# Kernel optimization log

Measured on AMD Instinct MI355X. Metric: run time of the kernel, lower is better.

## Reference

```python
"""Hybrid decoder layer (Hymba-style parallel head groups).

One trunk layer:
  h  = RMSNorm(x)
  z  = h @ W_in  (one combined projection; columns split between the two mixers)
  A  = causal sliding-window GQA (window 128) with ALiBi bias and per-head sinks
  R  = RWKV-7 time mixing (token-shift lerp, data-dependent decay, generalised delta-rule state)
  x  = x + concat([A, R]) @ W_out
  x  = x + relu(RMSNorm(x) @ W_up)^2 @ W_down
Then a final RMSNorm.

Inputs: x (BATCH, SEQ, D_MODEL) float32 plus per-layer parameters stacked on a leading DEPTH axis.
Output: (BATCH, SEQ, D_MODEL).
"""
import jax, jax.numpy as jnp
from jax import lax

D_MODEL = 1024
BATCH = 16
SEQ = 4096
DEPTH = 1

HEAD_DIM = 64
N_ATTN_HEADS = 8
N_KV_HEADS = 2
GQA_GROUP = N_ATTN_HEADS // N_KV_HEADS
ATTN_WIDTH = N_ATTN_HEADS * HEAD_DIM
KV_WIDTH = N_KV_HEADS * HEAD_DIM
N_RWKV_HEADS = 8
RWKV_WIDTH = N_RWKV_HEADS * HEAD_DIM
MIX_WIDTH = ATTN_WIDTH + RWKV_WIDTH
WINDOW = 128
BLOCK = 128
DECAY_LORA = 64
ICLR_LORA = 64
GATE_LORA = 128
RWKV_SHIFT_WIDTH = 3 * RWKV_WIDTH + DECAY_LORA + ICLR_LORA + GATE_LORA
IN_WIDTH = ATTN_WIDTH + 2 * KV_WIDTH + RWKV_SHIFT_WIDTH
D_FF = 4 * D_MODEL
RMS_EPS = 1e-6
GN_EPS = 64e-5
L2_EPS = 1e-12
NEG_INF = -1e30


def rms_norm(x, g):
    xf = x.astype(jnp.float32)
    y = xf * lax.rsqrt(jnp.mean(xf * xf, axis=-1, keepdims=True) + RMS_EPS)
    return (y * g.astype(jnp.float32)).astype(x.dtype)


def alibi_slopes():
    h = jnp.arange(1, N_ATTN_HEADS + 1, dtype=jnp.float32)
    return jnp.exp2(-8.0 * h / N_ATTN_HEADS)


def sliding_window_attention(q, k, v, sinks):
    B, T = q.shape[0], q.shape[1]
    nb = T // BLOCK
    qb = q.reshape(B, nb, BLOCK, N_KV_HEADS, GQA_GROUP, HEAD_DIM)

    def band(t):
        tp = jnp.pad(t, ((0, 0), (BLOCK, 0), (0, 0), (0, 0)))
        tp = tp.reshape(B, nb + 1, BLOCK, N_KV_HEADS, HEAD_DIM)
        return jnp.concatenate([tp[:, :-1], tp[:, 1:]], axis=2)

    kb, vb = band(k), band(v)
    s = jnp.einsum('bnqkgd,bnskd->bnkgqs', qb, kb).astype(jnp.float32) * (HEAD_DIM ** -0.5)
    qi = jnp.arange(BLOCK)[:, None]
    kj = jnp.arange(2 * BLOCK)[None, :]
    dist = qi - kj + BLOCK
    bias = -alibi_slopes().reshape(N_KV_HEADS, GQA_GROUP, 1, 1) * dist.astype(jnp.float32)
    key_pos = jnp.arange(nb)[:, None] * BLOCK + jnp.arange(2 * BLOCK)[None, :] - BLOCK
    valid = ((dist >= 0) & (dist < WINDOW))[None] & (key_pos >= 0)[:, None, :]
    s = jnp.where(valid[None, :, None, None], s + bias, NEG_INF)
    sink = sinks.astype(jnp.float32).reshape(1, 1, N_KV_HEADS, GQA_GROUP, 1, 1)
    m = jnp.maximum(jnp.max(s, axis=-1, keepdims=True), sink)
    e = jnp.exp(s - m)
    p = e / (jnp.sum(e, axis=-1, keepdims=True) + jnp.exp(sink - m))
    o = jnp.einsum('bnkgqs,bnskd->bnqkgd', p.astype(vb.dtype), vb)
    return o.reshape(B, T, ATTN_WIDTH)


def rwkv7_recurrence(r, w, k, v, a, b):
    B, _, H, N = r.shape

    def step(S, inp):
        rt, wt, kt, vt, at, bt = inp
        sa = jnp.einsum('bhij,bhj->bhi', S, at)
        S = S * wt[:, :, None, :] + sa[..., None] * bt[:, :, None, :] + vt[..., None] * kt[:, :, None, :]
        return S, jnp.einsum('bhij,bhj->bhi', S, rt)

    xs = tuple(jnp.moveaxis(t, 1, 0) for t in (r, w, k, v, a, b))
    S0 = jnp.zeros((B, H, N, N), jnp.float32)
    _, y = lax.scan(step, S0, xs)
    return jnp.moveaxis(y, 0, 1)


def rwkv7_time_mix(xr, xk, xv, xw, xa, xg, w0, w2, a0, a2, g2, k_k, k_a, r_k, ln_w, ln_b):
    out_dtype = xr.dtype
    f = lambda t: t.astype(jnp.float32)
    xr, xk, xv, xw, xa, xg = f(xr), f(xk), f(xv), f(xw), f(xa), f(xg)
    B, T, _ = xr.shape
    heads = lambda t: t.reshape(B, T, N_RWKV_HEADS, HEAD_DIM)
    w_log = -jax.nn.softplus(-(f(w0) + jnp.tanh(xw) @ f(w2))) - 0.5
    decay = jnp.exp(-jnp.exp(w_log))
    a = jax.nn.sigmoid(f(a0) + xa @ f(a2))
    g = jax.nn.sigmoid(xg) @ f(g2)
    kk = heads(xk * f(k_k))
    kk = kk / jnp.maximum(jnp.sqrt(jnp.sum(kk * kk, axis=-1, keepdims=True)), L2_EPS)
    k = xk * (1.0 + (a - 1.0) * f(k_a))
    r_h, k_h, v_h, a_h = heads(xr), heads(k), heads(xv), heads(a)
    y = rwkv7_recurrence(r_h, heads(decay), k_h, v_h, -kk, kk * a_h)
    mu = jnp.mean(y, axis=-1, keepdims=True)
    var = jnp.mean(jnp.square(y - mu), axis=-1, keepdims=True)
    y = ((y - mu) * lax.rsqrt(var + GN_EPS)).reshape(B, T, RWKV_WIDTH) * f(ln_w) + f(ln_b)
    bonus = jnp.sum(r_h * k_h * f(r_k).reshape(N_RWKV_HEADS, HEAD_DIM), axis=-1, keepdims=True) * v_h
    y = (y + bonus.reshape(B, T, RWKV_WIDTH)) * g
    return y.astype(out_dtype)


def setup_inputs(seed: int = 0) -> dict:
    key = jax.random.key(seed)
    ks = jax.random.split(key, 20)
    f32 = jnp.float32
    L = DEPTH

    def nrm(k, shape, scale):
        return jax.random.normal(k, shape, f32) * scale

    return {
        'x': nrm(ks[0], (BATCH, SEQ, D_MODEL), 1.0),
        'attn_norm_g': 1.0 + nrm(ks[1], (L, D_MODEL), 0.02),
        'w_in': nrm(ks[2], (L, D_MODEL, IN_WIDTH), D_MODEL ** -0.5),
        'attn_sinks': nrm(ks[3], (L, N_ATTN_HEADS), 1.0),
        'rwkv_mu': jax.random.uniform(ks[4], (L, RWKV_SHIFT_WIDTH), f32),
        'w0': jax.random.uniform(ks[5], (L, RWKV_WIDTH), f32, -4.0, 0.0),
        'w2': nrm(ks[6], (L, DECAY_LORA, RWKV_WIDTH), 0.5 * DECAY_LORA ** -0.5),
        'a0': nrm(ks[7], (L, RWKV_WIDTH), 0.1),
        'a2': nrm(ks[8], (L, ICLR_LORA, RWKV_WIDTH), ICLR_LORA ** -0.5),
        'g2': nrm(ks[9], (L, GATE_LORA, RWKV_WIDTH), GATE_LORA ** -0.5),
        'k_k': 0.85 + nrm(ks[10], (L, RWKV_WIDTH), 0.02),
        'k_a': 1.0 + nrm(ks[11], (L, RWKV_WIDTH), 0.02),
        'r_k': nrm(ks[12], (L, RWKV_WIDTH), 0.1),
        'ln_x_w': 1.0 + nrm(ks[13], (L, RWKV_WIDTH), 0.02),
        'ln_x_b': nrm(ks[14], (L, RWKV_WIDTH), 0.02),
        'w_out': nrm(ks[15], (L, MIX_WIDTH, D_MODEL), MIX_WIDTH ** -0.5),
        'mlp_norm_g': 1.0 + nrm(ks[16], (L, D_MODEL), 0.02),
        'w_up': nrm(ks[17], (L, D_MODEL, D_FF), D_MODEL ** -0.5),
        'w_down': nrm(ks[18], (L, D_FF, D_MODEL), D_FF ** -0.5),
        'final_norm_g': 1.0 + nrm(ks[19], (D_MODEL,), 0.02),
    }


def reference(x, attn_norm_g, w_in, attn_sinks, rwkv_mu, w0, w2, a0, a2, g2, k_k, k_a, r_k,
              ln_x_w, ln_x_b, w_out, mlp_norm_g, w_up, w_down, final_norm_g):
    B, T, _ = x.shape
    c1 = ATTN_WIDTH
    c2 = c1 + KV_WIDTH
    c3 = c2 + KV_WIDTH
    r1 = RWKV_WIDTH
    r2 = 2 * RWKV_WIDTH
    r3 = 3 * RWKV_WIDTH
    r4 = r3 + DECAY_LORA
    r5 = r4 + ICLR_LORA
    for l in range(DEPTH):
        h = rms_norm(x, attn_norm_g[l])
        z = h @ w_in[l]
        q = z[..., :c1].reshape(B, T, N_ATTN_HEADS, HEAD_DIM)
        ka = z[..., c1:c2].reshape(B, T, N_KV_HEADS, HEAD_DIM)
        va = z[..., c2:c3].reshape(B, T, N_KV_HEADS, HEAD_DIM)
        attn_out = sliding_window_attention(q, ka, va, attn_sinks[l])
        zr = z[..., c3:]
        zr_prev = jnp.pad(zr, ((0, 0), (1, 0), (0, 0)))[:, :-1]
        zs = zr + (zr_prev - zr) * rwkv_mu[l]
        rwkv_out = rwkv7_time_mix(zs[..., :r1], zs[..., r1:r2], zs[..., r2:r3],
                                  zs[..., r3:r4], zs[..., r4:r5], zs[..., r5:],
                                  w0[l], w2[l], a0[l], a2[l], g2[l], k_k[l], k_a[l], r_k[l],
                                  ln_x_w[l], ln_x_b[l])
        x = x + jnp.concatenate([attn_out, rwkv_out], axis=-1) @ w_out[l]
        h = rms_norm(x, mlp_norm_g[l])
        x = x + jnp.square(jax.nn.relu(h @ w_up[l])) @ w_down[l]
    return rms_norm(x, final_norm_g)
```

## Files before the change

kernel.hip:

```cpp
#include <hip/hip_runtime.h>
#include <hip/hip_cooperative_groups.h>
#include <cstdio>
#include <cstdint>
namespace cg = cooperative_groups;
namespace pg8 {
#define PG8_LAS __attribute__((address_space(3)))
typedef unsigned short bf16_t;
typedef short bf16x8 __attribute__((ext_vector_type(8)));
typedef float f32x4 __attribute__((ext_vector_type(4)));
typedef unsigned u32x4 __attribute__((ext_vector_type(4)));
constexpr int BM = 256, BK = 64, HALF = 128, HTB = HALF * BK * 2  , STAGE_BYTES = 8 * HTB, NXCD = 8, WGM = 8;

__host__ __device__ __forceinline__ int lds_byte(int r, int c) { const int st = (r >> 4) * 2 + (c >> 5), rr = r & 15, cc = c & 31, ob = rr * 64 + cc * 2; return st * 1024 + (ob ^ (((ob >> 9) & 1) << 5)); }
__host__ __device__ __forceinline__ void stage_rc(int b, int& R, int& C) { const int st = b / 1024, sb = b % 1024, swz = sb ^ (((sb >> 9) & 1) << 5); R = (st >> 1) * 16 + swz / 64; C = (st & 1) * 32 + (swz % 64) / 2; }
__host__ __device__ __forceinline__ int perm32(int rho) { const int n = rho >> 4, i = rho & 15; return 8 * (i >> 2) + 4 * n + (i & 3); }

struct Unit { int pm, pn; };
struct Gemm { const bf16_t* A; const bf16_t* Bt; int M, N, K; };

struct StaticOrder {
    int nM, nN, nwg, G, c;
    __host__ __device__ void init(int M, int N, int G_, int c_) { nM = M / BM; nN = N / BM; nwg = nM * nN; G = G_; c = c_; }
    __host__ __device__ bool next(int i, Unit& u) const {
        const long L = (long)i * G + c; if (L >= nwg) return false;
// ... 313 lines not shown
            xb_add(&bar[XB_XGEN(b.x)], 1u);
            asm volatile("s_waitcnt vmcnt(0)" ::: "memory");
        } else {
            XB_SPIN(xb_ld(&bar[XB_XGEN(b.x)]) == gen, bar);
            __builtin_amdgcn_fence(__ATOMIC_ACQUIRE, "agent");
            asm volatile("s_waitcnt vmcnt(0)" ::: "memory");
        }
    }
    __syncthreads();
}

__device__ __forceinline__ void team_barrier(unsigned* cnt, unsigned np) {
    VM_WAIT(); __syncthreads();
    if (threadIdx.x == 0) {
        __builtin_amdgcn_fence(__ATOMIC_RELEASE, "agent"); VM_WAIT();
        __hip_atomic_fetch_add(cnt, 1u, __ATOMIC_RELAXED, __HIP_MEMORY_SCOPE_AGENT);
        unsigned sp = 0;
        while (__hip_atomic_load(cnt, __ATOMIC_RELAXED, __HIP_MEMORY_SCOPE_AGENT) < np) { __builtin_amdgcn_s_sleep(2); if (++sp > (1u << 22)) break; }
        __builtin_amdgcn_fence(__ATOMIC_ACQUIRE, "agent"); VM_WAIT();
    }
    __syncthreads();
}
__device__ __forceinline__ void p0_transpose_item(const float* W, int K, int N, bf16* WT, LAS float* scr, int item, int lane) {
    const int nblk = N / 32, kb = item / nblk, nb = item % nblk, k0 = 64 * kb, n0 = 32 * nb;
#pragma unroll 8
    for (int i = 0; i < 32; ++i) { const int kk = 2 * i + (lane >> 5); scr[kk * 33 + (lane & 31)] = W[(size_t)(k0 + kk) * N + n0 + (lane & 31)]; }
    LDS_WAIT(); asm volatile("" ::: "memory");
    const int c = lane & 7;
#pragma unroll
    for (int j = 0; j < 4; ++j) { const int n = (lane >> 3) + 8 * j; const LAS float* s = scr + (8 * c) * 33 + n;
        v4u o; o.x = pk2(s[0 * 33], s[1 * 33]); o.y = pk2(s[2 * 33], s[3 * 33]); o.z = pk2(s[4 * 33], s[5 * 33]); o.w = pk2(s[6 * 33], s[7 * 33]);
        *(GAS v4u*)(WT + (size_t)(n0 + n) * K + k0 + 8 * c) = o; }
    LDS_WAIT(); asm volatile("" ::: "memory");
}
template <int NR> __device__ __forceinline__ void rms_rows_to_bf16(const float* x0, size_t xstride, const float* g, bf16* o0, size_t ostride, int lane) {
    const GAS f32x4* gr = (const GAS f32x4*)g + lane;
    f32x4 v[NR][4]; float s[NR];
#pragma unroll
    for (int r = 0; r < NR; ++r) { const GAS f32x4* xr = (const GAS f32x4*)(x0 + r * xstride) + lane;
#pragma unroll
        for (int j = 0; j < 4; ++j) v[r][j] = xr[64 * j]; }
#pragma unroll
    for (int r = 0; r < NR; ++r) { float a = 0.f;
#pragma unroll
        for (int j = 0; j < 4; ++j) a += (v[r][j].x * v[r][j].x + v[r][j].y * v[r][j].y) + (v[r][j].z * v[r][j].z + v[r][j].w * v[r][j].w);
        s[r] = a; }
#pragma unroll
    for (int r = 0; r < NR; ++r) { const float rstd = __builtin_amdgcn_rsqf(wsum(s[r]) * (1.f / D) + RMS_EPS);
        GAS unsigned long long* o8 = (GAS unsigned long long*)(o0 + r * ostride) + lane;
#pragma unroll
        for (int j = 0; j < 4; ++j) { const f32x4 gg = gr[64 * j]; o8[64 * j] = (unsigned long long)pk2(v[r][j].x * rstd * gg.x, v[r][j].y * rstd * gg.y) | ((unsigned long long)pk2(v[r][j].z * rstd * gg.z, v[r][j].w * rstd * gg.w) << 32); } }
}
template <int NR> __device__ __forceinline__ void rms_rows_inplace(float* x0, size_t xstride, const float* g, int lane) {
    const GAS f32x4* gr = (const GAS f32x4*)g + lane;
    f32x4 v[NR][4]; float s[NR];
#pragma unroll
    for (int r = 0; r < NR; ++r) { const GAS f32x4* xr = (const GAS f32x4*)(x0 + r * xstride) + lane;
#pragma unroll
        for (int j = 0; j < 4; ++j) v[r][j] = xr[64 * j]; }
#pragma unroll
    for (int r = 0; r < NR; ++r) { float a = 0.f;
#pragma unroll
        for (int j = 0; j < 4; ++j) a += (v[r][j].x * v[r][j].x + v[r][j].y * v[r][j].y) + (v[r][j].z * v[r][j].z + v[r][j].w * v[r][j].w);
        s[r] = a; }
#pragma unroll
    for (int r = 0; r < NR; ++r) { const float rstd = __builtin_amdgcn_rsqf(wsum(s[r]) * (1.f / D) + RMS_EPS);
        GAS f32x4* xr = (GAS f32x4*)(x0 + r * xstride) + lane;
#pragma unroll
        for (int j = 0; j < 4; ++j) { const f32x4 gg = gr[64 * j]; xr[64 * j] = v[r][j] * rstd * gg; } }
}

__device__ __forceinline__ void lora_in_row(const bf16* Z, const float* mu, bf16* AL, int m, int lane) {
    const int c = 4 * lane;
    const v2u zc = *(const GAS v2u*)(Z + (size_t)m * INW + 2304 + c);
    const bool hasp = (m % T) != 0;
    const v2u zp = *(const GAS v2u*)(Z + (size_t)(hasp ? m - 1 : m) * INW + 2304 + c);
    const float fac = hasp ? 1.f : 0.f;
    const f32x4 mv = *(const GAS f32x4*)(mu + 1536 + c);
    float z[4] = {bflo(zc.x), bfhi(zc.x), bflo(zc.y), bfhi(zc.y)}, p[4] = {bflo(zp.x) * fac, bfhi(zp.x) * fac, bflo(zp.y) * fac, bfhi(zp.y) * fac}, o[4];
#pragma unroll
    for (int j = 0; j < 4; ++j) { const float v = z[j] + (p[j] - z[j]) * mv[j];
        o[j] = (c < 64) ? (1.f - 2.f / (1.f + __expf(2.f * v))) : ((c < 128) ? v : sigmoidf_(v)); }
    v2u w; w.x = pk2(o[0], o[1]); w.y = pk2(o[2], o[3]);
    *(GAS v2u*)(AL + (size_t)m * KLORA + c) = w;
}

constexpr int AT_KSTR = 144, AT_VSTR = 520, AT_VOFF = 256 * AT_KSTR;
__device__ __forceinline__ int crow(int r, int hi) { return (r & 3) + 8 * (r >> 2) + 4 * hi; }
__device__ __forceinline__ void attn_unit(LAS unsigned char* lds, const bf16* Z, bf16* MIX, const float* sinks, int b, int nb, int kvh) {
    const int tid = threadIdx.x, wid = __builtin_amdgcn_readfirstlane(tid >> 6), lane = tid & 63;
    __syncthreads();
#pragma unroll
    for (int i = 0; i < 4; ++i) {
        const int chunk = tid + 512 * i, key = chunk >> 3, c8 = chunk & 7, kpos = nb * 128 - 128 + key;
        v4u kv = (v4u){0u, 0u, 0u, 0u}, vv = (v4u){0u, 0u, 0u, 0u};
        if (kpos >= 0) { const bf16* zr = Z + (size_t)(b * T + kpos) * INW + 512 + kvh * 64 + c8 * 8; kv = *(const GAS v4u*)zr; vv = *(const GAS v4u*)(zr + 128); }
        *(LAS v4u*)(lds + key * AT_KSTR + c8 * 16) = kv;
        LAS unsigned short* vt = (LAS unsigned short*)(lds + AT_VOFF + (c8 * 8) * AT_VSTR + key * 2);
#pragma unroll
        for (int e = 0; e < 4; ++e) { vt[(2 * e) * (AT_VSTR / 2)] = (unsigned short)(vv[e] & 0xffffu); vt[(2 * e + 1) * (AT_VSTR / 2)] = (unsigned short)(vv[e] >> 16); }
    }
    __syncthreads();
    const int g = wid >> 1, hq = kvh * 4 + g, qhalf = wid & 1, q = lane & 31, hh = lane >> 5;
    const float slope = exp2f(-(float)(hq + 1)), sink = sinks[hq];
    for (int qt = 0; qt < 2; ++qt) {
        const int q0 = qhalf * 64 + qt * 32, qi = q0 + q, kt0 = q0 >> 5; const size_t m = (size_t)b * T + nb * 128 + qi;
        bf16x8 qf[4];
#pragma unroll
        for (int s = 0; s < 4; ++s) qf[s] = *(const GAS bf16x8*)(Z + m * INW + hq * 64 + 16 * s + 8 * hh);
        f32x16 sc[5];
#pragma unroll
        for (int i = 0; i < 5; ++i) {
#pragma unroll
            for (int r = 0; r < 16; ++r) sc[i][r] = 0.f;
#pragma unroll
            for (int s = 0; s < 4; ++s) { const bf16x8 a = *(const LAS bf16x8*)(lds + (32 * (kt0 + i) + q) * AT_KSTR + (16 * s + 8 * hh) * 2); sc[i] = __builtin_amdgcn_mfma_f32_32x32x16_bf16(a, qf[s], sc[i], 0, 0, 0); }
        }
        float mx = -1e30f;
#pragma unroll
        for (int i = 0; i < 5; ++i)
#pragma unroll
            for (int r = 0; r < 16; ++r) { const int kj = 32 * (kt0 + i) + crow(r, hh), dist = qi - kj + 128; const bool valid = (dist >= 0) && (dist < 128) && (nb * 128 - 128 + kj >= 0);
                const float v = valid ? (sc[i][r] * 0.125f - slope * (float)dist) : -1e30f; sc[i][r] = v; mx = fmaxf(mx, v); }
        mx = fmaxf(mx, __shfl_xor(mx, 32)); mx = fmaxf(mx, sink);
        float sum = 0.f;
#pragma unroll
        for (int i = 0; i < 5; ++i)
#pragma unroll
            for (int r = 0; r < 16; ++r) { const float e = __expf(sc[i][r] - mx); sc[i][r] = e; sum += e; }
        sum += __shfl_xor(sum, 32);
        const float inv = 1.0f / (sum + __expf(sink - mx));
        f32x16 o[2];
#pragma unroll
        for (int r = 0; r < 16; ++r) { o[0][r] = 0.f; o[1][r] = 0.f; }
#pragma unroll
        for (int i = 0; i < 5; ++i)
#pragma unroll
            for (int s = 0; s < 2; ++s) {
                v4u pw;
#pragma unroll
                for (int j = 0; j < 4; ++j) pw[j] = pk2(sc[i][8 * s + 2 * j] * inv, sc[i][8 * s + 2 * j + 1] * inv);
                const bf16x8 xs = __builtin_bit_cast(bf16x8, pw);
                const int kb = 32 * (kt0 + i) + 16 * s + 4 * hh;
#pragma unroll
                for (int dt = 0; dt < 2; ++dt) { const LAS unsigned char* vp = lds + AT_VOFF + (dt * 32 + q) * AT_VSTR + kb * 2;
                    const s16x4 lo = *(const LAS s16x4*)vp, hi = *(const LAS s16x4*)(vp + 16);
                    const bf16x8 pa = __builtin_shufflevector(lo, hi, 0, 1, 2, 3, 4, 5, 6, 7);
                    o[dt] = __builtin_amdgcn_mfma_f32_32x32x16_bf16(pa, xs, o[dt], 0, 0, 0); }
            }
        bf16* orow = MIX + m * D + hq * 64 + 4 * hh;
#pragma unroll
        for (int dt = 0; dt < 2; ++dt)
#pragma unroll
            for (int r4 = 0; r4 < 4; ++r4) { v2u w; w.x = pk2(o[dt][4 * r4], o[dt][4 * r4 + 1]); w.y = pk2(o[dt][4 * r4 + 2], o[dt][4 * r4 + 3]); *(GAS v2u*)(orow + dt * 32 + 8 * r4) = w; }
    }
}

constexpr int TC = 16, NCH = T / TC;
constexpr int SC_W = 0, SC_A = TC * 64, SC_B = 2 * TC * 64, SC_K = 3 * TC * 64, SC_R = 4 * TC * 64, SC_V = 5 * TC * 64, SC_G = 6 * TC * 64, SC_BON = 7 * TC * 64, SC_YP = 7 * TC * 64 + 64, SC_BUF = SC_YP + TC * 32 * 4;
static_assert(2 * SC_BUF * 4 <= 131072, "scan LDS");
struct ScanConst { f32x4 mu_r, mu_k, mu_v, w0, a0, kk, ka, rk; };
struct ScanRaw { v2u zr[3], zp[3], lo[3]; float fac; };
__device__ __forceinline__ f32x4 unpack4(v2u p) { return (f32x4){bflo(p.x), bfhi(p.x), bflo(p.y), bfhi(p.y)}; }
__device__ __forceinline__ float sum4(f32x4 v) { return (v.x + v.y) + (v.z + v.w); }
__device__ __forceinline__ void scan_load(ScanRaw& R, const bf16* Z, const bf16* LORA, int b, int h, int t0, int k4, int lane) {
    const int t = 4 * k4 + (lane >> 4), hc = h * 64 + 4 * (lane & 15); const size_t m = (size_t)b * T + t0 + t; const bool hasp = (t0 + t) > 0; R.fac = hasp ? 1.f : 0.f;
    const bf16* zrow = Z + m * INW + ZR0 + hc; const bf16* prow = hasp ? zrow - INW : zrow; const bf16* lrow = LORA + m * NLORA + hc;
#pragma unroll
    for (int j = 0; j < 3; ++j) { R.zr[j] = *(const GAS v2u*)(zrow + 512 * j); R.zp[j] = *(const GAS v2u*)(prow + 512 * j); R.lo[j] = *(const GAS v2u*)(lrow + 512 * j); }
}
__device__ __forceinline__ void scan_store(LAS float* buf, const ScanRaw& R, int k4, int lane, const ScanConst& c) {
    const int t = 4 * k4 + (lane >> 4), cg = lane & 15;
    const f32x4 zr = unpack4(R.zr[0]), zk = unpack4(R.zr[1]), zv = unpack4(R.zr[2]);
    const f32x4 xr = zr + (unpack4(R.zp[0]) * R.fac - zr) * c.mu_r, xk = zk + (unpack4(R.zp[1]) * R.fac - zk) * c.mu_k, xv = zv + (unpack4(R.zp[2]) * R.fac - zv) * c.mu_v;
    const f32x4 lw = unpack4(R.lo[0]) + c.w0, la = unpack4(R.lo[1]) + c.a0, g = unpack4(R.lo[2]);
    f32x4 w, a;
#pragma unroll
    for (int e = 0; e < 4; ++e) { w[e] = __expf(-0.60653066f * sigmoidf_(lw[e])); a[e] = sigmoidf_(la[e]); }
    const f32x4 kkr = xk * c.kk; const float ss = red16(sum4(kkr * kkr)); const f32x4 kk = kkr * __builtin_amdgcn_rsqf(fmaxf(ss, 1e-24f));
    const f32x4 k = xk * (1.f + (a - 1.f) * c.ka);
    const float bon = red16(sum4(xr * k * c.rk));
    *(LAS f32x4*)(buf + SC_W + t * 64 + 4 * cg) = w; *(LAS f32x4*)(buf + SC_A + t * 64 + 4 * cg) = -kk; *(LAS f32x4*)(buf + SC_B + t * 64 + 4 * cg) = kk * a; *(LAS f32x4*)(buf + SC_K + t * 64 + 4 * cg) = k;
    *(LAS f32x4*)(buf + SC_R + t * 64 + 4 * cg) = xr; *(LAS f32x4*)(buf + SC_V + t * 64 + 4 * cg) = xv; *(LAS f32x4*)(buf + SC_G + t * 64 + 4 * cg) = g; if (cg == 0) buf[SC_BON + t] = bon;
}
__device__ __forceinline__ void scan_output(const LAS float* buf, float* Y, bf16* PB, bf16* QB, int b, int h, int half, int t0, int k4, int lane, f32x2 lnw2, f32x2 lnb2) {
    const int t = 4 * k4 + (lane >> 4), cg = lane & 15, row = half * 32 + 2 * cg; const size_t m = (size_t)b * T + t0 + t;
    const LAS f32x4* yp = (const LAS f32x4*)(buf + SC_YP + (t * 32 + 2 * cg) * 4);
    f32x2 y; y.x = sum4(yp[0]); y.y = sum4(yp[1]);
    const f32x2 v = *(const LAS f32x2*)(buf + SC_V + t * 64 + row), g = *(const LAS f32x2*)(buf + SC_G + t * 64 + row);
    const float bon = buf[SC_BON + t];
    const f32x2 P = g * lnw2, Q = (lnb2 + v * bon) * g;
    const size_t off = m * 512 + h * 64 + row;
    *(GAS f32x2*)(Y + off) = y; *(GAS unsigned*)(PB + off) = pk2(P.x, P.y); *(GAS unsigned*)(QB + off) = pk2(Q.x, Q.y);
}
struct ScanOps { f32x4 a, w, b, k, r; float v0, v1; };
__device__ __forceinline__ void scan_ops_load(ScanOps& o, const LAS float* buf, int t, int slice, int vrow) {
    o.a = *(const LAS f32x4*)(buf + SC_A + t * 64 + slice * 4); o.w = *(const LAS f32x4*)(buf + SC_W + t * 64 + slice * 4); o.b = *(const LAS f32x4*)(buf + SC_B + t * 64 + slice * 4);
    o.k = *(const LAS f32x4*)(buf + SC_K + t * 64 + slice * 4); o.r = *(const LAS f32x4*)(buf + SC_R + t * 64 + slice * 4);
    o.v0 = buf[SC_V + t * 64 + vrow]; o.v1 = buf[SC_V + t * 64 + vrow + 16];
}
__device__ __forceinline__ void scan_steps(LAS float* buf, f32x2 (&S0)[2], f32x2 (&S1)[2], int slice, int rq, int vrow) {
    ScanOps cur; scan_ops_load(cur, buf, 0, slice, vrow);
    float yp0 = 0.f, yp1 = 0.f;
#pragma unroll
    for (int t = 0; t < TC; ++t) {
        ScanOps nxt; if (t + 1 < TC) scan_ops_load(nxt, buf, t + 1, slice, vrow);
        __builtin_amdgcn_sched_barrier(0);
        const f32x2 a[2] = {cur.a.xy, cur.a.zw}, w[2] = {cur.w.xy, cur.w.zw}, bb[2] = {cur.b.xy, cur.b.zw}, k[2] = {cur.k.xy, cur.k.zw}, r[2] = {cur.r.xy, cur.r.zw};
        const f32x2 d0 = S0[0] * a[0] + S0[1] * a[1], d1 = S1[0] * a[0] + S1[1] * a[1];
        float e0 = d0.x + d0.y, e1 = d1.x + d1.y;
        e0 += dppf<0xB1>(e0); e1 += dppf<0xB1>(e1); yp0 += dppf<0xB1>(yp0); yp1 += dppf<0xB1>(yp1);
        e0 += dppf<0x4E>(e0); e1 += dppf<0x4E>(e1); yp0 += dppf<0x4E>(yp0); yp1 += dppf<0x4E>(yp1);
        e0 += dppf<0x141>(e0); e1 += dppf<0x141>(e1);
        if (t > 0) { buf[SC_YP + ((t - 1) * 32 + rq) * 4 + (slice >> 2)] = yp0; buf[SC_YP + ((t - 1) * 32 + rq + 16) * 4 + (slice >> 2)] = yp1; }
        e0 += dppf<0x140>(e0); e1 += dppf<0x140>(e1);
        const f32x2 sa0v = {e0, e0}, sa1v = {e1, e1}, v0v = {cur.v0, cur.v0}, v1v = {cur.v1, cur.v1};
#pragma unroll
        for (int q = 0; q < 2; ++q) { S0[q] = S0[q] * w[q] + (sa0v * bb[q] + v0v * k[q]); S1[q] = S1[q] * w[q] + (sa1v * bb[q] + v1v * k[q]); }
        const f32x2 y0 = S0[0] * r[0] + S0[1] * r[1], y1 = S1[0] * r[0] + S1[1] * r[1];
        yp0 = y0.x + y0.y; yp1 = y1.x + y1.y;
        __builtin_amdgcn_sched_barrier(0);
        if (t + 1 < TC) cur = nxt;
    }
    yp0 = red4(yp0); yp1 = red4(yp1);
    buf[SC_YP + ((TC - 1) * 32 + rq) * 4 + (slice >> 2)] = yp0; buf[SC_YP + ((TC - 1) * 32 + rq + 16) * 4 + (slice >> 2)] = yp1;
}
__device__ __forceinline__ void scan_unit(LAS float* lds, const bf16* Z, const bf16* LORA, float* Y, bf16* PB, bf16* QB, const Args& args, int b, int h, int half) {
    const int tid = threadIdx.x, wid = __builtin_amdgcn_readfirstlane(tid >> 6), lane = tid & 63;
    __syncthreads();
    if (wid < 4) {
        const int slice = tid & 15, rq = tid >> 4, vrow = half * 32 + rq;
        f32x2 S0[2], S1[2];
#pragma unroll
        for (int q = 0; q < 2; ++q) { S0[q] = (f32x2){0.f, 0.f}; S1[q] = (f32x2){0.f, 0.f}; }
        WG_BAR_LDS();
        for (int ch = 0; ch < NCH; ++ch) { scan_steps(lds + (ch & 1) * SC_BUF, S0, S1, slice, rq, vrow); WG_BAR_LDS(); }
    } else {
        const int k4 = wid - 4, hc4 = h * 64 + 4 * (lane & 15), row = h * 64 + half * 32 + 2 * (lane & 15);
        ScanConst c; c.mu_r = *(const GAS f32x4*)(args.in[4] + hc4); c.mu_k = *(const GAS f32x4*)(args.in[4] + 512 + hc4); c.mu_v = *(const GAS f32x4*)(args.in[4] + 1024 + hc4); c.w0 = *(const GAS f32x4*)(args.in[5] + hc4); c.a0 = *(const GAS f32x4*)(args.in[7] + hc4);
        c.kk = *(const GAS f32x4*)(args.in[10] + hc4); c.ka = *(const GAS f32x4*)(args.in[11] + hc4); c.rk = *(const GAS f32x4*)(args.in[12] + hc4);
        const f32x2 lnw2 = *(const GAS f32x2*)(args.in[13] + row), lnb2 = *(const GAS f32x2*)(args.in[14] + row);
        ScanRaw Re, Ro; scan_load(Re, Z, LORA, b, h, 0, k4, lane); scan_store(lds, Re, k4, lane, c); scan_load(Ro, Z, LORA, b, h, TC, k4, lane); scan_load(Re, Z, LORA, b, h, 2 * TC, k4, lane);
        WG_BAR_LDS();
        for (int ch = 0; ch < NCH; ch += 2) {
            {
                LAS float* oth = lds + SC_BUF;
                if (ch > 0) scan_output(oth, Y, PB, QB, b, h, half, (ch - 1) * TC, k4, lane, lnw2, lnb2);
                scan_store(oth, Ro, k4, lane, c);
                if (ch + 3 < NCH) scan_load(Ro, Z, LORA, b, h, (ch + 3) * TC, k4, lane);
                WG_BAR_LDS();
            }
            {
                LAS float* oth = lds;
                scan_output(oth, Y, PB, QB, b, h, half, ch * TC, k4, lane, lnw2, lnb2);
                if (ch + 2 < NCH) { scan_store(oth, Re, k4, lane, c); if (ch + 4 < NCH) scan_load(Re, Z, LORA, b, h, (ch + 4) * TC, k4, lane); }
                WG_BAR_LDS();
            }
        }
        scan_output(lds + ((NCH - 1) & 1) * SC_BUF, Y, PB, QB, b, h, half, (NCH - 1) * TC, k4, lane, lnw2, lnb2);
    }
    __syncthreads();
}
__device__ __forceinline__ void rwkv_post_panel(const float* Y, const bf16* PB, const bf16* QB, bf16* MIX, int pm, int wave, int lane) {
    const int tsub = lane >> 4, cg = lane & 15;
    for (int j0 = 0; j0 < 64; j0 += 4) {
        f32x4 y[4]; v2u p[4], q[4];
#pragma unroll
        for (int u = 0; u < 4; ++u) { const size_t off = (size_t)(pm * 256 + (j0 + u) * 4 + tsub) * 512 + wave * 64 + 4 * cg; y[u] = *(const GAS f32x4*)(Y + off); p[u] = *(const GAS v2u*)(PB + off); q[u] = *(const GAS v2u*)(QB + off); }
#pragma unroll
        for (int u = 0; u < 4; ++u) { const size_t m = (size_t)(pm * 256 + (j0 + u) * 4 + tsub);
            const float mean = red16(sum4(y[u])) * (1.f / 64.f); const f32x4 d = y[u] - mean; const float var = red16(sum4(d * d)) * (1.f / 64.f);
            const f32x4 o = d * __builtin_amdgcn_rsqf(var + GN_EPS) * unpack4(p[u]) + unpack4(q[u]);
            v2u pw; pw.x = pk2(o[0], o[1]); pw.y = pk2(o[2], o[3]);
            *(GAS v2u*)(MIX + m * D + 512 + wave * 64 + 4 * cg) = pw; }
    }
}

__global__ void __launch_bounds__(NWAVES * 64, 2) mk_fwd(Args args) {
    extern __shared__ __attribute__((aligned(16))) unsigned char lds_raw[];
    LAS unsigned char* lds = (LAS unsigned char*)lds_raw;
    cg::grid_group grid = cg::this_grid();
    volatile LAS unsigned* bar_st = (volatile LAS unsigned*)(lds + 131072 + 64);
    if (threadIdx.x == 0) { bar_st[0] = 0u; bar_st[1] = 0u; }
    __syncthreads();
    const int tid = threadIdx.x, lane = tid & 63, wave = __builtin_amdgcn_readfirstlane(tid >> 6);
    const int G = gridDim.x, bx = blockIdx.x;
    unsigned char* ws = args.ws;
    const float* x = args.in[0]; float* out = args.out;
    bf16* WIN = (bf16*)(ws + WS_WIN); bf16* WOUT = (bf16*)(ws + WS_WOUT); bf16* WUP = (bf16*)(ws + WS_WUP); bf16* WDOWN = (bf16*)(ws + WS_WDOWN); bf16* BL = (bf16*)(ws + WS_BL);
    bf16* MIX = (bf16*)(ws + WS_MIX); float* Yb = (float*)(ws + WS_XN); bf16* PB = (bf16*)(ws + WS_PB); bf16* QB = (bf16*)(ws + WS_QB); bf16* XN = (bf16*)(ws + WS_XN); bf16* Zb = (bf16*)(ws + WS_Z); bf16* AL = (bf16*)(ws + WS_ALORA); bf16* LORA = (bf16*)(ws + WS_LORA); bf16* HB = (bf16*)(ws + WS_H);

    {
        LAS float* scr = (LAS float*)(lds + wave * 16384);
        const int gw = bx * NWAVES + wave, NGW = G * NWAVES;
        constexpr int I_IN = (D / 64) * (INW / 32), I_OUT = (D / 64) * (D / 32), I_UP = (D / 64) * (FF / 32), I_DN = (FF / 64) * (D / 32);
        constexpr int NITEMS = I_IN + I_OUT + I_UP + I_DN;
        for (int it = gw; it < NITEMS; it += NGW) {
            int r = it;
            if (r < I_IN) { p0_transpose_item(args.in[2], D, INW, WIN, scr, r, lane); continue; } r -= I_IN;
            if (r < I_OUT) { p0_transpose_item(args.in[15], D, D, WOUT, scr, r, lane); continue; } r -= I_OUT;
            if (r < I_UP) { p0_transpose_item(args.in[17], D, FF, WUP, scr, r, lane); continue; } r -= I_UP;
            p0_transpose_item(args.in[18], FF, D, WDOWN, scr, r, lane);
        }
        if (bx == 0) for (int i = tid; i < 16384; i += NWAVES * 64) ((unsigned*)ws)[i] = 0u;
        for (int idx = bx * (NWAVES * 64) + tid; idx < NLORA * KLORA; idx += G * NWAVES * 64) {
            const int n = idx / KLORA, k = idx % KLORA; float v = 0.f;
            if (n < 512) { if (k < 64) v = args.in[6][k * 512 + n]; }
            else if (n < 1024) { if (k >= 64 && k < 128) v = args.in[8][(k - 64) * 512 + (n - 512)]; }
            else { if (k >= 128) v = args.in[9][(k - 128) * 512 + (n - 1024)]; }
            BL[idx] = (bf16)f2bf(v);
        }
        for (int m = gw * 4; m < M; m += NGW * 4) rms_rows_to_bf16<4>(x + (size_t)m * D, D, args.in[1], XN + (size_t)m * D, D, lane);
    }
    grid.sync();
    const XcdBarrier xbar = xcd_barrier_post((unsigned*)ws + 8192, bar_st);
    for (int rep_ = 0; rep_ < REP_P1; ++rep_) {
        pg8::Gemm g{XN, WIN, M, INW, D}; pg8::StaticOrder S; S.init(M, INW, G, bx);
        pg8::EpiBf16<0> E{Zb, INW, nullptr, 0, 0, 1.f};
#ifndef NO_P1
        pg8::gemm_phase<pg8::EpiBf16<0>, pg8::StaticOrder, PG8_ALIGN, PG8_SP2>(lds, g, S, E);
#endif
    }
    xcd_barrier(xbar);
    if (bx < M / 256) { const int pm = bx;
        for (int r = wave * 4; r < 256; r += NWAVES * 4) {
#pragma unroll
            for (int q = 0; q < 4; ++q) lora_in_row(Zb, args.in[4], AL, pm * 256 + r + q, lane); }
        wg_global_sync();
        pg8::Gemm g{AL, BL, M, NLORA, KLORA}; pg8::PanelOrder S{pm, NLORA / 256};
        pg8::EpiBf16<0> E{LORA, NLORA, nullptr, 0, 0, 1.f};
#ifndef NO_P1B
        pg8::gemm_phase<pg8::EpiBf16<0>, pg8::PanelOrder, PG8_ALIGN, PG8_SP2>(lds, g, S, E);
#endif
    }
    xcd_barrier(xbar);
    {
        for (int u = bx; u < BATCH * 32 * 2; u += G) attn_unit(lds, Zb, MIX, args.in[3], u >> 6, (u >> 1) & 31, u & 1);
        for (int u = bx; u < BATCH * 16; u += G) scan_unit((LAS float*)lds, Zb, LORA, Yb, PB, QB, args, u >> 4, (u >> 1) & 7, u & 1);
    }
    xcd_barrier(xbar);
    for (int rep_ = 0; rep_ < REP_CHAIN; ++rep_) if (bx < M / 256) { const int pm = bx;
        rwkv_post_panel(Yb, PB, QB, MIX, pm, wave, lane);
        wg_global_sync();
        { pg8::Gemm g{MIX, WOUT, M, D, D}; pg8::PanelOrder S{pm, D / 256}; pg8::EpiResF32 E{x, out, D};

#ifndef NO_P35
          pg8::gemm_phase<pg8::EpiResF32, pg8::PanelOrder, PG8_ALIGN, PG8_SP2>(lds, g, S, E);
#endif
 }
        wg_global_sync();
        for (int r = wave * 4; r < 256; r += NWAVES * 4) rms_rows_to_bf16<4>(out + (size_t)(pm * 256 + r) * D, D, args.in[16], XN + (size_t)(pm * 256 + r) * D, D, lane);
        wg_global_sync();
        for (int r4_ = 0; r4_ < REP_P4; ++r4_)
        { pg8::Gemm g{XN, WUP, M, FF, D}; pg8::PanelOrder S{pm, FF / 256}; pg8::EpiBf16<2> E{HB, FF, nullptr, 0, 0, 1.f};

#ifndef NO_P4
          pg8::gemm_phase<pg8::EpiBf16<2>, pg8::PanelOrder, PG8_ALIGN, PG8_SP2>(lds, g, S, E);
#endif
 }
        wg_global_sync();
        { const int xq = bx & 7, role = (bx >> 3) & 3, q = bx >> 5; unsigned* tcnt = (unsigned*)ws + (size_t)(q * 8 + xq) * 128;
          team_barrier(tcnt, 4u);
          pg8::Gemm g{HB, WDOWN, M, D, FF}; pg8::TeamOrder S{q * 32 + xq, 8, role, 4, 1}; pg8::EpiResF32 E{out, out, D};
          pg8::gemm_phase<pg8::EpiResF32, pg8::TeamOrder, PG8_ALIGN, PG8_SP2>(lds, g, S, E);
          team_barrier(tcnt + 64, 4u); }
        for (int r = wave * 4; r < 256; r += NWAVES * 4) rms_rows_inplace<4>(out + (size_t)(pm * 256 + r) * D, D, args.in[19], lane);
    }
}

extern "C" void kernel_launch(void* const* d_in, const int* in_sizes, int n_in, void* d_out, int out_size, void* d_ws, size_t ws_size, hipStream_t stream) {
    static int grid = 0;
    if (grid == 0) {
        if (n_in != 20 || in_sizes[0] != M * D || out_size != M * D || ws_size < WS_END) { fprintf(stderr, "kernel_launch: unexpected shapes (n_in %d, in0 %d, out %d, ws %zu)\n", n_in, n_in > 0 ? in_sizes[0] : -1, out_size, ws_size); grid = -1; return; }
        int dev = 0, cus = 0, per_cu = 0;
        if (hipGetDevice(&dev) != hipSuccess || hipDeviceGetAttribute(&cus, hipDeviceAttributeMultiprocessorCount, dev) != hipSuccess) { grid = -1; return; }
        if (hipFuncSetAttribute((const void*)mk_fwd, hipFuncAttributeMaxDynamicSharedMemorySize, LDS_BYTES) != hipSuccess) { fprintf(stderr, "kernel_launch: hipFuncSetAttribute failed\n"); grid = -1; return; }
        if (hipOccupancyMaxActiveBlocksPerMultiprocessor(&per_cu, (const void*)mk_fwd, NWAVES * 64, LDS_BYTES) != hipSuccess || per_cu < 1) { fprintf(stderr, "kernel_launch: occupancy query says %d\n", per_cu); (void)hipGetLastError(); per_cu = 1; }
        if (cus < M / 256) { fprintf(stderr, "kernel_launch: needs >= 256 CUs\n"); grid = -1; return; }
        grid = M / 256;
    }
    if (grid < 0) return;
    Args a{};
    for (int i = 0; i < 20; ++i) a.in[i] = (const float*)d_in[i];
    a.out = (float*)d_out; a.ws = (unsigned char*)d_ws;
    void* kargs[] = {&a};
    hipError_t e = hipLaunchCooperativeKernel((const void*)mk_fwd, dim3(grid), dim3(NWAVES * 64), kargs, LDS_BYTES, stream);
    if (e != hipSuccess) fprintf(stderr, "kernel_launch: cooperative launch failed: %s (grid %d)\n", hipGetErrorString(e), grid);
}
```

Baseline: 2.642 ms.

## Split W_out and W_up GEMMs across four-workgroup teams instead of per-panel ownership

The post-scan chain (W_out GEMM, RMSNorm, W_up GEMM, W_down GEMM) previously had each workgroup own one 256-row panel for W_out and W_up, with only W_down shared across a team of four workgroups. Now W_out and W_up also use TeamOrder tiling across the same four-workgroup teams, separated by counter-based team barriers. The change also enlarges the zeroed barrier-counter region and moves the XCD barrier state to make room for the extra counters. It also removes the REP_CHAIN/REP_P4 repeat loops and the NO_P35/NO_P4 compile switches. The aim is better load balance and shared operand reuse within a team, at the cost of extra team barriers and cross-workgroup dependencies on the rows each team covers.

```diff
diff --git a/kernel.hip b/kernel.hip
--- a/kernel.hip
+++ b/kernel.hip
@@ -639,7 +639,7 @@
             if (r < I_UP) { p0_transpose_item(args.in[17], D, FF, WUP, scr, r, lane); continue; } r -= I_UP;
             p0_transpose_item(args.in[18], FF, D, WDOWN, scr, r, lane);
         }
-        if (bx == 0) for (int i = tid; i < 16384; i += NWAVES * 64) ((unsigned*)ws)[i] = 0u;
+        if (bx == 0) for (int i = tid; i < 32768; i += NWAVES * 64) ((unsigned*)ws)[i] = 0u;
         for (int idx = bx * (NWAVES * 64) + tid; idx < NLORA * KLORA; idx += G * NWAVES * 64) {
             const int n = idx / KLORA, k = idx % KLORA; float v = 0.f;
             if (n < 512) { if (k < 64) v = args.in[6][k * 512 + n]; }
@@ -650,7 +650,7 @@
         for (int m = gw * 4; m < M; m += NGW * 4) rms_rows_to_bf16<4>(x + (size_t)m * D, D, args.in[1], XN + (size_t)m * D, D, lane);
     }
     grid.sync();
-    const XcdBarrier xbar = xcd_barrier_post((unsigned*)ws + 8192, bar_st);
+    const XcdBarrier xbar = xcd_barrier_post((unsigned*)ws + 16384, bar_st);
     for (int rep_ = 0; rep_ < REP_P1; ++rep_) {
         pg8::Gemm g{XN, WIN, M, INW, D}; pg8::StaticOrder S; S.init(M, INW, G, bx);
         pg8::EpiBf16<0> E{Zb, INW, nullptr, 0, 0, 1.f};
@@ -676,31 +676,21 @@
         for (int u = bx; u < BATCH * 16; u += G) scan_unit((LAS float*)lds, Zb, LORA, Yb, PB, QB, args, u >> 4, (u >> 1) & 7, u & 1);
     }
     xcd_barrier(xbar);
-    for (int rep_ = 0; rep_ < REP_CHAIN; ++rep_) if (bx < M / 256) { const int pm = bx;
+    if (bx < M / 256) { const int pm = bx;
+        const int xq = bx & 7, role = (bx >> 3) & 3, q = bx >> 5, tp0 = q * 32 + xq; unsigned* tcnt = (unsigned*)ws + (size_t)(q * 8 + xq) * 256;
         rwkv_post_panel(Yb, PB, QB, MIX, pm, wave, lane);
-        wg_global_sync();
-        { pg8::Gemm g{MIX, WOUT, M, D, D}; pg8::PanelOrder S{pm, D / 256}; pg8::EpiResF32 E{x, out, D};
-
-#ifndef NO_P35
-          pg8::gemm_phase<pg8::EpiResF32, pg8::PanelOrder, PG8_ALIGN, PG8_SP2>(lds, g, S, E);
-#endif
- }
-        wg_global_sync();
+        team_barrier(tcnt, 4u);
+        { pg8::Gemm g{MIX, WOUT, M, D, D}; pg8::TeamOrder S{tp0, 8, role, 4, 1}; pg8::EpiResF32 E{x, out, D};
+          pg8::gemm_phase<pg8::EpiResF32, pg8::TeamOrder, PG8_ALIGN, PG8_SP2>(lds, g, S, E); }
+        team_barrier(tcnt + 32, 4u);
         for (int r = wave * 4; r < 256; r += NWAVES * 4) rms_rows_to_bf16<4>(out + (size_t)(pm * 256 + r) * D, D, args.in[16], XN + (size_t)(pm * 256 + r) * D, D, lane);
-        wg_global_sync();
-        for (int r4_ = 0; r4_ < REP_P4; ++r4_)
-        { pg8::Gemm g{XN, WUP, M, FF, D}; pg8::PanelOrder S{pm, FF / 256}; pg8::EpiBf16<2> E{HB, FF, nullptr, 0, 0, 1.f};
-
-#ifndef NO_P4
-          pg8::gemm_phase<pg8::EpiBf16<2>, pg8::PanelOrder, PG8_ALIGN, PG8_SP2>(lds, g, S, E);
-#endif
- }
-        wg_global_sync();
-        { const int xq = bx & 7, role = (bx >> 3) & 3, q = bx >> 5; unsigned* tcnt = (unsigned*)ws + (size_t)(q * 8 + xq) * 128;
-          team_barrier(tcnt, 4u);
-          pg8::Gemm g{HB, WDOWN, M, D, FF}; pg8::TeamOrder S{q * 32 + xq, 8, role, 4, 1}; pg8::EpiResF32 E{out, out, D};
-          pg8::gemm_phase<pg8::EpiResF32, pg8::TeamOrder, PG8_ALIGN, PG8_SP2>(lds, g, S, E);
-          team_barrier(tcnt + 64, 4u); }
+        team_barrier(tcnt + 64, 4u);
+        { pg8::Gemm g{XN, WUP, M, FF, D}; pg8::TeamOrder S{tp0, 8, role * 4, 4, 4}; pg8::EpiBf16<2> E{HB, FF, nullptr, 0, 0, 1.f};
+          pg8::gemm_phase<pg8::EpiBf16<2>, pg8::TeamOrder, PG8_ALIGN, PG8_SP2>(lds, g, S, E); }
+        team_barrier(tcnt + 96, 4u);
+        { pg8::Gemm g{HB, WDOWN, M, D, FF}; pg8::TeamOrder S{tp0, 8, role, 4, 1}; pg8::EpiResF32 E{out, out, D};
+          pg8::gemm_phase<pg8::EpiResF32, pg8::TeamOrder, PG8_ALIGN, PG8_SP2>(lds, g, S, E); }
+        team_barrier(tcnt + 128, 4u);
         for (int r = wave * 4; r < 256; r += NWAVES * 4) rms_rows_inplace<4>(out + (size_t)(pm * 256 + r) * D, D, args.in[19], lane);
     }
 }
```

Result: faster. 2.587 ms (-2.1%).
